# Optimization experiments

Measured on AMD Instinct MI355X. Metric: run time of the kernel, lower is better.

## Reference

```python
import jax, jax.numpy as jnp
from jax import lax

D_MODEL = 1024
BATCH = 2
SEQ = 16384
DEPTH = 1
DEC_BATCH = 32
DEC_SEQ = 32
PAST_LEN = 4096

CHUNK = 64
BAND_CHUNKS = 8
ATT_BAND = BAND_CHUNKS * CHUNK
A_HEADS = 8
A_DH = 64
A_WIDTH = A_HEADS * A_DH
M_HEADS = 4
M_DH = 128
M_WIDTH = M_HEADS * M_DH
D_MIX = A_WIDTH + M_WIDTH
REL_CLIP = 128
N_REL = 2 * REL_CLIP + 1
CONV_W = 4
D_FF = 2816
EPS = 1e-6
NEG = -1e30

OFF_AK = A_WIDTH
OFF_AV = 2 * A_WIDTH
OFF_MQK = 3 * A_WIDTH
OFF_MV = OFF_MQK + 2 * M_WIDTH
OFF_MO = OFF_MV + M_WIDTH
OFF_MG = OFF_MO + M_WIDTH
D_IN = OFF_MG + 2 * M_HEADS


def rmsnorm(x, g):
    xf = x.astype(jnp.float32)
    y = xf * lax.rsqrt(jnp.mean(xf * xf, axis=-1, keepdims=True) + EPS)
    return (y * g.astype(jnp.float32)).astype(x.dtype)


def head_rmsnorm(x, g, n_heads):
    B, L, W = x.shape
    y = rmsnorm(x.reshape(B, L, n_heads, W // n_heads), g.reshape(n_heads, W // n_heads))
    return y.reshape(B, L, W)


def ffn_half(x, g, w1, w3, w2):
    h = rmsnorm(x, g)
    return x + 0.5 * ((jax.nn.silu(h @ w1) * (h @ w3)) @ w2)


def causal_conv(u, buf, w, b):
    L = u.shape[1]
    full = jnp.concatenate([buf.astype(u.dtype), u], axis=1)
    y = b
    for j in range(CONV_W):
        y = y + full[:, j:j + L] * w[j]
    return y, full[:, full.shape[1] - (CONV_W - 1):]


def mixer_inputs(h, w_in, conv_w, conv_b, gate_bias, conv_buf):
    f32 = jnp.float32
    B, L = h.shape[:2]
    z = h @ w_in
    aq = z[..., :OFF_AK].reshape(B, L, A_HEADS, A_DH)
    ak = z[..., OFF_AK:OFF_AV].reshape(B, L, A_HEADS, A_DH)
    av = z[..., OFF_AV:OFF_MQK].reshape(B, L, A_HEADS, A_DH)
    qk, new_buf = causal_conv(z[..., OFF_MQK:OFF_MV], conv_buf, conv_w, conv_b)
    qk = jax.nn.silu(qk)
    to_heads = lambda t: t.reshape(B, L, M_HEADS, M_DH).transpose(0, 2, 1, 3).astype(f32)
    mq = to_heads(qk[..., :M_WIDTH])
    mk = to_heads(qk[..., M_WIDTH:]) * (M_DH ** -0.5)
    mv = to_heads(z[..., OFF_MV:OFF_MO])
    og = jax.nn.sigmoid(z[..., OFF_MO:OFF_MG])
    g = z[..., OFF_MG:D_IN].astype(f32) + gate_bias.astype(f32)
    ig = g[..., :M_HEADS].transpose(0, 2, 1)
    lf = jax.nn.log_sigmoid(g[..., M_HEADS:]).transpose(0, 2, 1)
    return (aq, ak, av), (mq, mk, mv, ig, lf), og, new_buf


def band_attention(q, k, v, qpos, kpos, kvalid, rel_bias):
    s = jnp.einsum('bqhd,bkhd->bhqk', q, k).astype(jnp.float32) * (A_DH ** -0.5)
    idx = jnp.clip(qpos[:, None] - kpos[None, :], -REL_CLIP, REL_CLIP) + REL_CLIP
    s = s + rel_bias[:, idx].astype(jnp.float32)[None]
    s = jnp.where(kvalid[None, None, None, :], s, NEG)
    p = jax.nn.softmax(s, axis=-1).astype(v.dtype)
    return jnp.einsum('bhqk,bkhd->bqhd', p, v)


def attn_prompt(q, k, v, rel_bias):
    B, S = q.shape[:2]
    nc = S // CHUNK
    pad = ((0, 0), (ATT_BAND, 0), (0, 0), (0, 0))
    kp = jnp.pad(k, pad)
    vp = jnp.pad(v, pad)
    qc = jnp.moveaxis(q.reshape(B, nc, CHUNK, A_HEADS, A_DH), 1, 0)
    band = ATT_BAND + CHUNK

    def one_chunk(args):
        c, qb = args
        start = c * CHUNK
        kb = lax.dynamic_slice_in_dim(kp, start, band, axis=1)
        vb = lax.dynamic_slice_in_dim(vp, start, band, axis=1)
        qpos = start + jnp.arange(CHUNK)
        kpos = start - ATT_BAND + jnp.arange(band)
        return band_attention(qb, kb, vb, qpos, kpos, kpos >= 0, rel_bias)

    out = lax.map(one_chunk, (jnp.arange(nc), qc))
    return jnp.moveaxis(out, 0, 1).reshape(B, S, A_WIDTH)


def attn_sample(q, k, v, ck, cv, rel_bias):
    Lc, T = ck.shape[1], q.shape[1]
    kk = jnp.concatenate([ck.astype(k.dtype), k], axis=1)
    vv = jnp.concatenate([cv.astype(v.dtype), v], axis=1)
    qpos = PAST_LEN + jnp.arange(T)
    kpos = PAST_LEN - Lc + jnp.arange(Lc + T)
    out = band_attention(q, kk, vv, qpos, kpos, jnp.ones((Lc + T,), bool), rel_bias)
    return out.reshape(q.shape[0], T, A_WIDTH)


def mlstm_chunk(carry, inp):
    C, n, m = carry
    q, k, v, ig, lf = inp
    L = q.shape[2]
    b = jnp.cumsum(lf, axis=-1)
    causal = jnp.tril(jnp.ones((L, L), bool))
    D = jnp.where(causal, b[..., :, None] - b[..., None, :] + ig[..., None, :], -jnp.inf)
    inter = b + m[..., None]
    mt = jnp.maximum(inter, jnp.max(D, axis=-1))
    Dw = jnp.exp(D - mt[..., None])
    iw = jnp.exp(inter - mt)
    s = jnp.einsum('bhtd,bhsd->bhts', q, k) * Dw
    num = iw[..., None] * jnp.einsum('bhtd,bhde->bhte', q, C) + jnp.einsum('bhts,bhse->bhte', s, v)
    den = iw * jnp.einsum('bhtd,bhd->bht', q, n) + jnp.sum(s, axis=-1)
    h = num / jnp.maximum(jnp.abs(den), jnp.exp(-mt))[..., None]
    bL = b[..., -1]
    m_new = mt[..., -1]
    wk = jnp.exp(bL[..., None] - b + ig - m_new[..., None])
    decay = jnp.exp(bL + m - m_new)
    C_new = decay[..., None, None] * C + jnp.einsum('bhs,bhsd,bhse->bhde', wk, k, v)
    n_new = decay[..., None] * n + jnp.einsum('bhs,bhsd->bhd', wk, k)
    return (C_new, n_new, m_new), h


def mlstm_prompt(mq, mk, mv, ig, lf):
    B, H, S, _ = mq.shape
    nc = S // CHUNK
    to_chunks = lambda t: jnp.moveaxis(t.reshape((B, H, nc, CHUNK) + t.shape[3:]), 2, 0)
    f32 = jnp.float32
    init = (jnp.zeros((B, H, M_DH, M_DH), f32), jnp.zeros((B, H, M_DH), f32), jnp.zeros((B, H), f32))
    carry, hs = lax.scan(mlstm_chunk, init, (to_chunks(mq), to_chunks(mk), to_chunks(mv), to_chunks(ig), to_chunks(lf)))
    h = jnp.moveaxis(hs, 0, 2).reshape(B, H, S, M_DH)
    return h, carry


def mixer_output(a_out, m_h, og, norm_m, w_out):
    B, L = a_out.shape[:2]
    m_h = m_h.transpose(0, 2, 1, 3).reshape(B, L, M_WIDTH).astype(a_out.dtype) * og
    m_h = head_rmsnorm(m_h, norm_m, M_HEADS)
    return jnp.concatenate([a_out, m_h], axis=-1) @ w_out


def setup_inputs(seed: int = 0) -> dict:
    key = jax.random.key(seed)
    ks = iter(jax.random.split(key, 40))
    f32 = jnp.float32

    def nrm(shape, scale):
        return jax.random.normal(next(ks), shape, f32) * scale

    def gain(shape):
        return 1.0 + nrm(shape, 0.02)

    att_cache = min(ATT_BAND, PAST_LEN)
    x_prompt = nrm((BATCH, SEQ, D_MODEL), 1.0)
    x_sample = nrm((DEC_BATCH, DEC_SEQ, D_MODEL), 1.0)
    cache_attn_k = nrm((DEPTH, DEC_BATCH, att_cache, A_HEADS, A_DH), 1.0)
    cache_attn_v = nrm((DEPTH, DEC_BATCH, att_cache, A_HEADS, A_DH), 1.0)
    state_mlstm_C = nrm((DEPTH, DEC_BATCH, M_HEADS, M_DH, M_DH), 0.3)
    state_mlstm_n = nrm((DEPTH, DEC_BATCH, M_HEADS, M_DH), 1.0)
    state_mlstm_m = nrm((DEPTH, DEC_BATCH, M_HEADS), 0.5)
    state_mlstm_conv = nrm((DEPTH, DEC_BATCH, CONV_W - 1, 2 * M_WIDTH), 1.0)
    fbias = jnp.linspace(3.0, 6.0, M_HEADS).astype(f32)
    gate_bias = jnp.concatenate([nrm((DEPTH, M_HEADS), 0.1), fbias + nrm((DEPTH, M_HEADS), 0.1)], axis=-1)
    return {
        'x_prompt': x_prompt,
        'x_sample': x_sample,
        'cache_attn_k': cache_attn_k,
        'cache_attn_v': cache_attn_v,
        'state_mlstm_C': state_mlstm_C,
        'state_mlstm_n': state_mlstm_n,
        'state_mlstm_m': state_mlstm_m,
        'state_mlstm_conv': state_mlstm_conv,
        'norm_ffn1': gain((DEPTH, D_MODEL)),
        'w1_ffn1': nrm((DEPTH, D_MODEL, D_FF), D_MODEL ** -0.5),
        'w3_ffn1': nrm((DEPTH, D_MODEL, D_FF), D_MODEL ** -0.5),
        'w2_ffn1': nrm((DEPTH, D_FF, D_MODEL), D_FF ** -0.5),
        'norm_mix': gain((DEPTH, D_MODEL)),
        'w_in': nrm((DEPTH, D_MODEL, D_IN), D_MODEL ** -0.5),
        'conv_w': nrm((DEPTH, CONV_W, 2 * M_WIDTH), CONV_W ** -0.5),
        'conv_b': nrm((DEPTH, 2 * M_WIDTH), 0.02),
        'gate_bias': gate_bias,
        'rel_bias': nrm((DEPTH, A_HEADS, N_REL), 0.2),
        'norm_mlstm_out': gain((DEPTH, M_WIDTH)),
        'w_out': nrm((DEPTH, D_MIX, D_MODEL), D_MIX ** -0.5),
        'norm_ffn2': gain((DEPTH, D_MODEL)),
        'w1_ffn2': nrm((DEPTH, D_MODEL, D_FF), D_MODEL ** -0.5),
        'w3_ffn2': nrm((DEPTH, D_MODEL, D_FF), D_MODEL ** -0.5),
        'w2_ffn2': nrm((DEPTH, D_FF, D_MODEL), D_FF ** -0.5),
        'norm_final': gain((D_MODEL,)),
    }


def reference(x_prompt, x_sample, cache_attn_k, cache_attn_v, state_mlstm_C, state_mlstm_n,
              state_mlstm_m, state_mlstm_conv, norm_ffn1, w1_ffn1, w3_ffn1, w2_ffn1,
              norm_mix, w_in, conv_w, conv_b, gate_bias, rel_bias, norm_mlstm_out, w_out,
              norm_ffn2, w1_ffn2, w3_ffn2, w2_ffn2, norm_final):
    f32 = jnp.float32
    B, S = x_prompt.shape[:2]
    keep = min(ATT_BAND, S)
    xp, xs = x_prompt, x_sample
    kp_l, vp_l, Cp_l, np_l, mp_l, cp_l = [], [], [], [], [], []
    ks_l, vs_l, Cs_l, ns_l, ms_l, cs_l = [], [], [], [], [], []
    for l in range(DEPTH):
        xp = ffn_half(xp, norm_ffn1[l], w1_ffn1[l], w3_ffn1[l], w2_ffn1[l])
        xs = ffn_half(xs, norm_ffn1[l], w1_ffn1[l], w3_ffn1[l], w2_ffn1[l])

        zero_buf = jnp.zeros((B, CONV_W - 1, 2 * M_WIDTH), xp.dtype)
        (aq, ak, av), mins, og, buf = mixer_inputs(rmsnorm(xp, norm_mix[l]), w_in[l], conv_w[l],
                                                   conv_b[l], gate_bias[l], zero_buf)
        a_out = attn_prompt(aq, ak, av, rel_bias[l])
        m_h, (C, n, m) = mlstm_prompt(*mins)
        xp = xp + mixer_output(a_out, m_h, og, norm_mlstm_out[l], w_out[l])
        kp_l.append(ak[:, S - keep:])
        vp_l.append(av[:, S - keep:])
        Cp_l.append(C)
        np_l.append(n)
        mp_l.append(m)
        cp_l.append(buf)

        (aq, ak, av), mins, og, buf = mixer_inputs(rmsnorm(xs, norm_mix[l]), w_in[l], conv_w[l],
                                                   conv_b[l], gate_bias[l], state_mlstm_conv[l])
        a_out = attn_sample(aq, ak, av, cache_attn_k[l], cache_attn_v[l], rel_bias[l])
        carry0 = (state_mlstm_C[l].astype(f32), state_mlstm_n[l].astype(f32), state_mlstm_m[l].astype(f32))
        (C, n, m), m_h = mlstm_chunk(carry0, mins)
        xs = xs + mixer_output(a_out, m_h, og, norm_mlstm_out[l], w_out[l])
        ks_l.append(ak)
        vs_l.append(av)
        Cs_l.append(C)
        ns_l.append(n)
        ms_l.append(m)
        cs_l.append(buf)

        xp = ffn_half(xp, norm_ffn2[l], w1_ffn2[l], w3_ffn2[l], w2_ffn2[l])
        xs = ffn_half(xs, norm_ffn2[l], w1_ffn2[l], w3_ffn2[l], w2_ffn2[l])

    y_prompt = rmsnorm(xp, norm_final)
    y_sample = rmsnorm(xs, norm_final)
    return (y_prompt, y_sample,
            jnp.stack(kp_l), jnp.stack(vp_l), jnp.stack(Cp_l), jnp.stack(np_l), jnp.stack(mp_l), jnp.stack(cp_l),
            jnp.stack(ks_l), jnp.stack(vs_l), jnp.stack(Cs_l), jnp.stack(ns_l), jnp.stack(ms_l), jnp.stack(cs_l))
```

## Files before the change

kernel.hip:

```cpp
#include <hip/hip_runtime.h>
#include <hip/hip_cooperative_groups.h>
#include <cstdio>
#include <cstdint>
namespace cg = cooperative_groups;
namespace pg8 {
#define PG8_LAS __attribute__((address_space(3)))
typedef unsigned short bf16_t;
typedef short bf16x8 __attribute__((ext_vector_type(8)));
typedef float f32x4 __attribute__((ext_vector_type(4)));
typedef unsigned u32x4 __attribute__((ext_vector_type(4)));
typedef unsigned u32x2 __attribute__((ext_vector_type(2)));
constexpr int BM = 256, BK = 64, HALF = 128, HTB = HALF * BK * 2  , STAGE_BYTES = 8 * HTB, NXCD = 8, WGM = 8;

__host__ __device__ __forceinline__ int lds_byte(int r, int c) { const int st = (r >> 4) * 2 + (c >> 5), rr = r & 15, cc = c & 31, ob = rr * 64 + cc * 2; return st * 1024 + (ob ^ (((ob >> 9) & 1) << 5)); }
__host__ __device__ __forceinline__ void stage_rc(int b, int& R, int& C) { const int st = b / 1024, sb = b % 1024, swz = sb ^ (((sb >> 9) & 1) << 5); R = (st >> 1) * 16 + swz / 64; C = (st & 1) * 32 + (swz % 64) / 2; }
__host__ __device__ __forceinline__ int perm32(int rho) { const int n = rho >> 4, i = rho & 15; return 8 * (i >> 2) + 4 * n + (i & 3); }

struct Unit { int pm, pn, k0, nt, kp; };
struct Gemm { const bf16_t* A; const bf16_t* Bt; int M, N, K; };

struct StaticOrder {
    int nM, nN, nwg, G, c, ntK;
    __host__ __device__ void init(int M, int N, int G_, int c_, int K_) { nM = M / BM; nN = N / BM; nwg = nM * nN; G = G_; c = c_; ntK = K_ / BK; }
    __host__ __device__ bool next(int i, Unit& u) const {
// ... 495 lines not shown
        const float rstd = 1.0f / sqrtf(s * (1.0f / DM) + 1e-6f);
#pragma unroll
        for (int j = 0; j < 4; ++j) v[j] = v[j] * rstd * g[j];
#pragma unroll
        for (int j = 0; j < 4; ++j) { u32x2 w; w.x = pk2(v[j].x, v[j].y); w.y = pk2(v[j].z, v[j].w); ((u32x2*)(H + (size_t)m * DM))[lane + 64 * j] = w; }
        if (MODE == 1) {
            float a8[8];
#pragma unroll
            for (int q = 0; q < 8; ++q) a8[q] = 0.f;
#pragma unroll
            for (int j = 0; j < 4; ++j)
#pragma unroll
                for (int i = 0; i < 4; ++i) { const LAS f32x4* wp = (const LAS f32x4*)(gwl + ((j * 4 + i) * 64 + lane) * 8); const f32x4 w0 = wp[0], w1 = wp[1]; const float xv = v[j][i];
                    a8[0] += xv * w0.x; a8[1] += xv * w0.y; a8[2] += xv * w0.z; a8[3] += xv * w0.w; a8[4] += xv * w1.x; a8[5] += xv * w1.y; a8[6] += xv * w1.z; a8[7] += xv * w1.w; }
#pragma unroll
            for (int q = 0; q < 8; ++q) a8[q] = wave_sum(a8[q]);
            float val = a8[0];
#pragma unroll
            for (int q = 1; q < 8; ++q) val = (lane == q) ? a8[q] : val;
            if (lane < 8) { val += gbias[lane]; if (lane >= 4) val = log_sigmoid(val); G[(size_t)m * 8 + lane] = val; }
        }
    }
}

#define ATT_LOADK(kf, kb_) do { const int kb__ = (kb_); \
        if (kb__ < nkb_cache) { \
            const float* kp = ck + ((size_t)(cb * 512 + kb__ * 32 + r32) * 8 + h) * 64 + hi * 8; \
            _Pragma("unroll") for (int ds = 0; ds < 4; ++ds) { const f32x4 a = *(const f32x4*)(kp + ds * 16), b = *(const f32x4*)(kp + ds * 16 + 4); \
                u32x4 p; p.x = pk2(a.x, a.y); p.y = pk2(a.z, a.w); p.z = pk2(b.x, b.y); p.w = pk2(b.z, b.w); kf[ds] = __builtin_bit_cast(bf16x8, p); } \
        } else { \
            const int kr = krow0 + (kb__ - nkb_cache) * 32; \
            _Pragma("unroll") for (int ds = 0; ds < 4; ++ds) kf[ds] = *(const bf16x8*)(KF + ((((size_t)(kr >> 5) * 8 + h) * 4 + ds) * 64 + lane) * 8); \
        } } while (0)
#define ATT_LOADV(vf, kb_) do { const int kb__ = (kb_); \
        if (kb__ < nkb_cache) { \
            _Pragma("unroll") for (int db = 0; db < 2; ++db) _Pragma("unroll") for (int ks = 0; ks < 2; ++ks) { float t8[8]; \
                _Pragma("unroll") for (int j = 0; j < 8; ++j) { const int key = kb__ * 32 + 16 * ks + 8 * (j >> 2) + 4 * hi + (j & 3); t8[j] = cv[((size_t)(cb * 512 + key) * 8 + h) * 64 + db * 32 + r32]; } \
                vf[db][ks] = pack8f(t8); } \
        } else { \
            const int kr = krow0 + (kb__ - nkb_cache) * 32; \
            _Pragma("unroll") for (int db = 0; db < 2; ++db) _Pragma("unroll") for (int ks = 0; ks < 2; ++ks) vf[db][ks] = *(const bf16x8*)(VT + ((((((size_t)(kr >> 5) * 8 + h) * 2 + db) * 2 + ks) * 64 + lane) * 8)); \
        } } while (0)
__device__ __forceinline__ float xh_max(float v) { auto rr = __builtin_amdgcn_permlane32_swap(__float_as_uint(v), __float_as_uint(v), false, false); return fmaxf(__uint_as_float(rr[0]), __uint_as_float(rr[1])); }
__device__ __forceinline__ float xh_sum(float v) { auto rr = __builtin_amdgcn_permlane32_swap(__float_as_uint(v), __float_as_uint(v), false, false); return __uint_as_float(rr[0]) + __uint_as_float(rr[1]); }
#define ATT_QK(st, kf) do { _Pragma("unroll") for (int qb = 0; qb < NQB; ++qb) { \
            _Pragma("unroll") for (int r = 0; r < 16; ++r) st[qb][r] = 0.f; \
            _Pragma("unroll") for (int ds = 0; ds < 4; ++ds) st[qb] = MFMA32(kf[ds], qf[qb][ds], st[qb]); } } while (0)
#define ATT_SM_PV(st, vf, kb_) do { const int kposb = kpos0 + (kb_) * 32; \
        _Pragma("unroll") for (int qb = 0; qb < NQB; ++qb) { \
            const int qposb = qpos0 + qb * 32; \
            float bm = -1e30f; \
            if (qposb - kposb - 31 >= 128) { const float bias = rb[256]; \
                _Pragma("unroll") for (int r = 0; r < 16; ++r) { st[qb][r] = st[qb][r] * C2 + bias; bm = fmaxf(bm, st[qb][r]); } \
            } else { const int dq = qposb + r32 - kposb; \
                _Pragma("unroll") for (int r = 0; r < 16; ++r) { int d = dq - crow(r, hi); d = d < -128 ? -128 : (d > 128 ? 128 : d); st[qb][r] = st[qb][r] * C2 + rb[d + 128]; bm = fmaxf(bm, st[qb][r]); } \
            } \
            bm = xh_max(bm); \
            const float mnew = fmaxf(mrun[qb], bm), f = __builtin_amdgcn_exp2f(mrun[qb] - mnew); \
            float ps = 0.f; float p[16]; \
            _Pragma("unroll") for (int r = 0; r < 16; ++r) { p[r] = __builtin_amdgcn_exp2f(st[qb][r] - mnew); ps += p[r]; } \
            lrun[qb] = lrun[qb] * f + ps; mrun[qb] = mnew; \
            _Pragma("unroll") for (int db = 0; db < 2; ++db) _Pragma("unroll") for (int r = 0; r < 16; ++r) O[qb][db][r] *= f; \
            const bf16x8 p0 = pack8f(p), p1 = pack8f(p + 8); \
            _Pragma("unroll") for (int db = 0; db < 2; ++db) { O[qb][db] = MFMA32(vf[db][0], p0, O[qb][db]); O[qb][db] = MFMA32(vf[db][1], p1, O[qb][db]); } \
        } } while (0)
template <int NQB>
__device__ __forceinline__ void attn_unit(const bf16* Z, const bf16* KF, const bf16* VT, const float* ck, const float* cv, bf16* MIX, const LAS float* rb,
                                          int h, int qrow0, int krow0, int nkb_cache, int nkb_new, int cb, int qpos0, int kpos0, int lane) {
    const int r32 = lane & 31, hi = lane >> 5; constexpr float C2 = 0.125f * 1.4426950408889634f;
    bf16x8 qf[NQB][4];
#pragma unroll
    for (int qb = 0; qb < NQB; ++qb)
#pragma unroll
        for (int ds = 0; ds < 4; ++ds) qf[qb][ds] = *(const bf16x8*)(Z + (size_t)(qrow0 + qb * 32 + r32) * NZ + h * 64 + ds * 16 + hi * 8);
    float mrun[NQB], lrun[NQB]; f32x16 O[NQB][2];
#pragma unroll
    for (int qb = 0; qb < NQB; ++qb) { mrun[qb] = -1e30f; lrun[qb] = 0.f;
#pragma unroll
        for (int db = 0; db < 2; ++db)
#pragma unroll
            for (int r = 0; r < 16; ++r) O[qb][db][r] = 0.f; }
    const int nkb = nkb_cache + nkb_new;
    bf16x8 kfA[4], kfB[4], vf[2][2]; f32x16 st[NQB];
    if constexpr (NQB == 1) {
        bf16x8 vfB[2][2];
        ATT_LOADK(kfA, 0); ATT_LOADV(vf, 0);
        for (int kb = 0; kb < nkb; kb += 2) {
            if (kb + 1 < nkb) { ATT_LOADK(kfB, kb + 1); ATT_LOADV(vfB, kb + 1); }
            ATT_QK(st, kfA); ATT_SM_PV(st, vf, kb);
            if (kb + 1 < nkb) {
                if (kb + 2 < nkb) { ATT_LOADK(kfA, kb + 2); ATT_LOADV(vf, kb + 2); }
                ATT_QK(st, kfB); ATT_SM_PV(st, vfB, kb + 1); }
        }
    } else {
    ATT_LOADK(kfA, 0);
    for (int kb = 0; kb < nkb; kb += 2) {
        ATT_LOADV(vf, kb);
        if (kb + 1 < nkb) ATT_LOADK(kfB, kb + 1);
        ATT_QK(st, kfA); ATT_SM_PV(st, vf, kb);
        if (kb + 1 < nkb) { ATT_LOADV(vf, kb + 1);
            if (kb + 2 < nkb) ATT_LOADK(kfA, kb + 2);
            ATT_QK(st, kfB); ATT_SM_PV(st, vf, kb + 1); }
    }
    }
#pragma unroll
    for (int qb = 0; qb < NQB; ++qb) {
        const float lt = xh_sum(lrun[qb]); const float inv = 1.0f / lt;
        bf16* op = MIX + (size_t)(qrow0 + qb * 32 + r32) * DM + h * 64 + 4 * hi;
#pragma unroll
        for (int db = 0; db < 2; ++db)
#pragma unroll
            for (int a = 0; a < 4; ++a) { u32x2 w; w.x = pk2(O[qb][db][4 * a] * inv, O[qb][db][4 * a + 1] * inv); w.y = pk2(O[qb][db][4 * a + 2] * inv, O[qb][db][4 * a + 3] * inv);
                *(u32x2*)(op + db * 32 + 8 * a) = w; }
    }
}
#undef ATT_LOADK
#undef ATT_LOADV
#undef ATT_QK
#undef ATT_SM_PV

constexpr int VT_LD = 72;
__device__ __forceinline__ int tix(int row, int col) { return row * VT_LD + ((((col >> 3) ^ (row >> 3)) & 7) << 3) + (col & 7); }
constexpr int ML_WK = 16384, ML_VT = ML_WK + 128 * VT_LD * 2, ML_F = ML_VT + 128 * VT_LD * 2;
__device__ __forceinline__ void unit_gates(const float* G, int row0, int L, int h, int lane, float& b, float& g, float& bL, float& Gmax) {
    const bool valid = lane < L;
    const float ig = valid ? G[(size_t)(row0 + lane) * 8 + h] : 0.f, lf = valid ? G[(size_t)(row0 + lane) * 8 + 4 + h] : 0.f;
    b = lf;
#pragma unroll
    for (int o = 1; o < 64; o <<= 1) { const float x = __shfl_up(b, o); if (lane >= o) b += x; }
    g = valid ? ig - b : -1e30f;
    Gmax = wave_max(g);
    bL = __shfl(b, L - 1);
}
__device__ __forceinline__ void unit_decode(int u, int& row0, int& L, int& h, int& c, int& sb) {
    if (u < NU_P) { const int b = u >> 10; c = (u >> 2) & 255; h = u & 3; row0 = b * 16384 + c * 64; L = 64; sb = -1; }
    else { const int v = u - NU_P; sb = v >> 2; h = v & 3; c = 0; row0 = TP + sb * 32; L = 32; }
}
constexpr int ML_GATE = 57344;
__device__ __forceinline__ void mlstm_m1_phase(const Ptrs& P, LAS unsigned char* lds, int tid, int wave, int lane, int G_) {
    unsigned char* ws = P.ws;
    const bf16* Z = (const bf16*)(ws + WS_BIG); const float* G = (const float*)(ws + WS_G);
    bf16* QC = (bf16*)(ws + WS_QC); bf16* KC = (bf16*)(ws + WS_KC); bf16* DC = (bf16*)(ws + WS_DC); float* DN = (float*)(ws + WS_DN); float* SC = (float*)(ws + WS_SC);
    LAS bf16* wkT = (LAS bf16*)(lds + ML_WK); LAS bf16* vT = (LAS bf16*)(lds + ML_VT); LAS float* gt = (LAS float*)(lds + ML_GATE);
    const int nun = (NU - (int)blockIdx.x + G_ - 1) / G_;
    for (int k = wave; k < nun; k += NWAVES) { const int u = blockIdx.x + k * G_; int row0, L, h, c, sb; unit_decode(u, row0, L, h, c, sb);
        float b, g, bL, Gm; unit_gates(G, row0, L, h, lane, b, g, bL, Gm); LAS float* sWk = gt + (k & 15) * 68; sWk[lane] = (lane < L) ? __expf(g - Gm) : 0.f;
        if (lane == 0) { SC[2 * u] = bL; SC[2 * u + 1] = Gm;
            if (sb >= 0) { const int chn = u - NU_P; const float m = P.in[6][chn], Mx = fmaxf(m, Gm); sWk[64] = __expf(m - Mx); sWk[65] = __expf(Gm - Mx); P.out[O_MS + chn] = bL + Mx; } } }
    const int cg = tid & 31; const bool isk = cg >= 16; const int s0 = tid >> 5; const int vg = tid & 15; const int sv0 = tid >> 4;
    u32x4 zr[4][4], vr[2];
#define M1_LOAD(uu) do { int row0_, L_, h_, c_, sb_; unit_decode((uu), row0_, L_, h_, c_, sb_); const int ch_ = (isk ? 512 : 0) + h_ * 128 + 8 * (cg & 15); const int nit_ = L_ >> 4; \
        _Pragma("unroll") for (int i = 0; i < 4; ++i) if (i < nit_) _Pragma("unroll") for (int j = 0; j < 4; ++j) { const int p = s0 + 16 * i - 3 + j; \
            if (p >= 0 || c_ > 0) zr[i][j] = *(const u32x4*)(Z + (size_t)(row0_ + p) * NZ + 1024 + ch_); \
            else if (sb_ >= 0) { const float* sp = P.in[7] + ((size_t)sb_ * 3 + (3 + p)) * 1024 + ch_; const f32x4 a = *(const f32x4*)sp, b2 = *(const f32x4*)(sp + 4); \
                zr[i][j].x = pk2(a.x, a.y); zr[i][j].y = pk2(a.z, a.w); zr[i][j].z = pk2(b2.x, b2.y); zr[i][j].w = pk2(b2.z, b2.w); } \
            else zr[i][j] = (u32x4){0u, 0u, 0u, 0u}; } \
        _Pragma("unroll") for (int i = 0; i < 2; ++i) if (sv0 + 32 * i < L_) vr[i] = *(const u32x4*)(Z + (size_t)(row0_ + sv0 + 32 * i) * NZ + 2048 + h_ * 128 + 8 * vg); } while (0)
    if (nun > 0) M1_LOAD((int)blockIdx.x);
    __syncthreads();
    for (int k = 0; k < nun; ++k) { const int u = blockIdx.x + k * G_; int row0, L, h, c, sb; unit_decode(u, row0, L, h, c, sb);
        const int ch = (isk ? 512 : 0) + h * 128 + 8 * (cg & 15); const int nit = L >> 4; const LAS float* sWk = gt + (k & 15) * 68;
        f32x4 w[4][2], bb[2];
        { const float* cw = P.in[14]; const float* cbias = P.in[15];
#pragma unroll
          for (int j = 0; j < 4; ++j) { w[j][0] = *(const f32x4*)(cw + j * 1024 + ch); w[j][1] = *(const f32x4*)(cw + j * 1024 + ch + 4); }
          bb[0] = *(const f32x4*)(cbias + ch); bb[1] = *(const f32x4*)(cbias + ch + 4); }
#pragma unroll
        for (int i = 0; i < 2; ++i) if (sv0 + 32 * i < L) { const u32x4 r = vr[i]; LAS bf16* d = vT + tix(8 * vg, sv0 + 32 * i);
            d[0] = (bf16)(r.x & 0xffff); d[VT_LD] = (bf16)(r.x >> 16); d[2 * VT_LD] = (bf16)(r.y & 0xffff); d[3 * VT_LD] = (bf16)(r.y >> 16);
            d[4 * VT_LD] = (bf16)(r.z & 0xffff); d[5 * VT_LD] = (bf16)(r.z >> 16); d[6 * VT_LD] = (bf16)(r.w & 0xffff); d[7 * VT_LD] = (bf16)(r.w >> 16); }
#pragma unroll
        for (int i = 0; i < 4; ++i) if (i < nit) { const int s_ = s0 + 16 * i;
            float y[8];
#pragma unroll
            for (int e = 0; e < 4; ++e) { y[e] = bb[0][e]; y[4 + e] = bb[1][e]; }
#pragma unroll
            for (int j = 0; j < 4; ++j) { const u32x4 r = zr[i][j]; float x[8];
                x[0] = bflo(r.x); x[1] = bfhi(r.x); x[2] = bflo(r.y); x[3] = bfhi(r.y); x[4] = bflo(r.z); x[5] = bfhi(r.z); x[6] = bflo(r.w); x[7] = bfhi(r.w);
#pragma unroll
                for (int e = 0; e < 4; ++e) { y[e] += x[e] * w[j][0][e]; y[4 + e] += x[4 + e] * w[j][1][e]; } }
            const float sc = isk ? 0.08838834764831845f : 1.0f;
#pragma unroll
            for (int e = 0; e < 8; ++e) y[e] = silu(y[e]) * sc;
            u32x4 o; o.x = pk2(y[0], y[1]); o.y = pk2(y[2], y[3]); o.z = pk2(y[4], y[5]); o.w = pk2(y[6], y[7]);
            { const int d0 = 8 * (cg & 15), rw = row0 + s_; *(u32x4*)((isk ? KC : QC) + (((size_t)((rw >> 5) * 4 + h) * 8 + (d0 >> 4)) * 64 + ((d0 >> 3) & 1) * 32 + (rw & 31)) * 8) = o; }
            if (isk) { const float wk = sWk[s_];
#pragma unroll
                for (int e = 0; e < 8; ++e) wkT[tix(8 * (cg & 15) + e, s_)] = f2bf(y[e] * wk); }
        }
        __syncthreads();
        if (k + 1 < nun) M1_LOAD(u + G_);
        {
            const int r32 = lane & 31, hi = lane >> 5, eb = wave & 3, dp = wave >> 2; const int nks = L >> 4;
#pragma unroll
            for (int dbi = 0; dbi < 2; ++dbi) { const int db = dp * 2 + dbi; f32x16 acc;
#pragma unroll
                for (int r = 0; r < 16; ++r) acc[r] = 0.f;
#pragma unroll
                for (int ks = 0; ks < 4; ++ks) if (ks < nks) { const bf16x8 A = *(const LAS bf16x8*)(wkT + tix(db * 32 + r32, ks * 16 + hi * 8)), B = *(const LAS bf16x8*)(vT + tix(eb * 32 + r32, ks * 16 + hi * 8));
                    acc = MFMA32(A, B, acc); }
                if (sb < 0) {
#pragma unroll
                    for (int a = 0; a < 4; ++a) { u32x2 wv; wv.x = pk2(acc[4 * a], acc[4 * a + 1]); wv.y = pk2(acc[4 * a + 2], acc[4 * a + 3]);
                        *(u32x2*)(DC + ((((size_t)u * 4 + eb) * 8 + 2 * db + (a >> 1)) * 64 + (a & 1) * 32 + r32) * 8 + 4 * hi) = wv; } }
                else { const int chn = u - NU_P; const float dec = sWk[64], gn = sWk[65];
#pragma unroll
                    for (int r = 0; r < 16; ++r) { const size_t ci = (size_t)chn * 16384 + (db * 32 + crow(r, hi)) * 128 + eb * 32 + r32; P.out[O_CS + ci] = dec * P.in[4][ci] + gn * acc[r]; } } }
            if (tid < 128) { float sm = 0.f;
#pragma unroll
                for (int q = 0; q < 8; ++q) if (q * 8 < L) { const u32x4 r = *(const LAS u32x4*)(wkT + tix(tid, q * 8)); sm += (bflo(r.x) + bfhi(r.x)) + (bflo(r.y) + bfhi(r.y)) + (bflo(r.z) + bfhi(r.z)) + (bflo(r.w) + bfhi(r.w)); }
                if (sb < 0) DN[(size_t)u * 128 + tid] = sm; else { const int chn = u - NU_P; P.out[O_NS + chn * 128 + tid] = sWk[64] * P.in[5][chn * 128 + tid] + sWk[65] * sm; } }
        }
        __syncthreads();
    }
#undef M1_LOAD
}
__device__ __forceinline__ void mlstm_m2(const Ptrs& P, LAS unsigned char* lds, int tid, int wave, int lane, int G_) {
    unsigned char* ws = P.ws; float* out = P.out;
    bf16* DC = (bf16*)(ws + WS_DC); float* DN = (float*)(ws + WS_DN); const float* SC = (const float*)(ws + WS_SC); float* SM = (float*)(ws + WS_SC + 65536);
    LAS float* sDec = (LAS float*)lds;
    LAS float* sGn = (LAS float*)(lds + 8192);
    LAS float* sM = (LAS float*)(lds + 16384);
    {
        const int b = wave >> 2, h = wave & 3; float bL[4], Gm[4];
#pragma unroll
        for (int k = 0; k < 4; ++k) { const int u = b * 1024 + (4 * lane + k) * 4 + h; bL[k] = SC[2 * u]; Gm[k] = SC[2 * u + 1]; }
        float A = bL[0], D = Gm[0] + bL[0];
#pragma unroll
        for (int k = 1; k < 4; ++k) { D = fmaxf(D + bL[k], Gm[k] + bL[k]); A += bL[k]; }
#pragma unroll
        for (int o = 1; o < 64; o <<= 1) { const float Ap = __shfl_up(A, o), Dp = __shfl_up(D, o); if (lane >= o) { D = fmaxf(Dp + A, D); A = Ap + A; } }
        const float Ae = __shfl_up(A, 1), De = __shfl_up(D, 1);
        float m = lane ? fmaxf(Ae, De) : 0.f;
#pragma unroll
        for (int k = 0; k < 4; ++k) { const int c = 4 * lane + k; const float Mx = fmaxf(m, Gm[k]); sM[wave * 257 + c] = m; sDec[wave * 256 + c] = __expf(m - Mx); sGn[wave * 256 + c] = __expf(Gm[k] - Mx); m = bL[k] + Mx; }
        if (lane == 63) sM[wave * 257 + 256] = m;
    }
    __syncthreads();
    if (wave < 2) {
        for (int hv = ((int)blockIdx.x * 2 + wave) * 64 + lane; hv < 32768; hv += G_ * 128) { const int ch = hv >> 12, off = (hv & 4095) * 4, b = ch >> 2, h = ch & 3;
            bf16* p = DC + (size_t)(b * 1024 + h) * 16384 + off; float carry[4];
#pragma unroll
            for (int j = 0; j < 4; ++j) carry[j] = 0.f;
            for (int c = 0; c < 256; c += 32) { u32x2 x[32];
#pragma unroll
                for (int k = 0; k < 32; ++k) x[k] = *(const u32x2*)(p + (size_t)(c + k) * 65536);
#pragma unroll
                for (int k = 0; k < 32; ++k) { const float dec = sDec[ch * 256 + c + k], gn = sGn[ch * 256 + c + k];
                    u32x2 o; o.x = pk2(carry[0], carry[1]); o.y = pk2(carry[2], carry[3]);
                    *(u32x2*)(p + (size_t)(c + k) * 65536) = o;
                    carry[0] = dec * carry[0] + gn * bflo(x[k].x); carry[1] = dec * carry[1] + gn * bfhi(x[k].x); carry[2] = dec * carry[2] + gn * bflo(x[k].y); carry[3] = dec * carry[3] + gn * bfhi(x[k].y); } }
            const int pi = off >> 3, ee = (pi >> 9) * 32 + (pi & 31), dd = ((pi >> 6) & 7) * 16 + ((pi >> 5) & 1) * 8 + ((off >> 2) & 1) * 4;
#pragma unroll
            for (int j = 0; j < 4; ++j) out[O_CP + (size_t)ch * 16384 + (dd + j) * 128 + ee] = carry[j]; }
    } else if (wave == 3) {
        for (int i = blockIdx.x * 64 + lane; i < 1024; i += G_ * 64) { const int ch = i >> 7, d = i & 127, b = ch >> 2, h = ch & 3; float carry = 0.f;
            float* pn = DN + (size_t)(b * 1024 + h) * 128 + d;
            for (int c = 0; c < 256; c += 16) { float x[16];
#pragma unroll
                for (int k = 0; k < 16; ++k) x[k] = pn[(size_t)(c + k) * 512];
#pragma unroll
                for (int k = 0; k < 16; ++k) { pn[(size_t)(c + k) * 512] = carry; carry = sDec[ch * 256 + c + k] * carry + sGn[ch * 256 + c + k] * x[k]; } }
            out[O_NP + ch * 128 + d] = carry; }
    } else if (blockIdx.x == 0 && wave >= 4) {
        for (int i = tid - 256; i < NU_P; i += NTHR - 256) { const int b = i >> 10, c = (i >> 2) & 255, h = i & 3; SM[i] = sM[(b * 4 + h) * 257 + c]; }
        if (tid >= 256 && tid < 264) out[O_MP + tid - 256] = sM[(tid - 256) * 257 + 256];
    }
}
__device__ __forceinline__ void mlstm_m3_gates(const Ptrs& P, LAS unsigned char* lds, int wave, int lane, int G_) {
    unsigned char* ws = P.ws; const float* G = (const float*)(ws + WS_G); const float* DN = (const float*)(ws + WS_DN); const float* SM = (const float*)(ws + WS_SC + 65536);
    const int nun = (NU - (int)blockIdx.x + G_ - 1) / G_;
    for (int k = wave; k < nun; k += NWAVES) { const int u = blockIdx.x + k * G_; int row0, L, h, c, sb; unit_decode(u, row0, L, h, c, sb);
        LAS float* gtab = (LAS float*)(lds + ML_GATE) + (k & 15) * 384;
        const float* np_ = (sb < 0) ? DN + (size_t)u * 128 : P.in[5] + (size_t)(u - NU_P) * 128; const float n0 = np_[lane], n1 = np_[64 + lane];
        float b, g, bL, Gm; unit_gates(G, row0, L, h, lane, b, g, bL, Gm); const float mc = (sb < 0) ? SM[u] : P.in[6][u - NU_P];
        float Mx = g;
#pragma unroll
        for (int o = 1; o < 64; o <<= 1) { const float x = __shfl_up(Mx, o); if (lane >= o) Mx = fmaxf(Mx, x); }
        const float Mt = fmaxf(mc, Mx);
        gtab[lane] = g; gtab[64 + lane] = Mt; gtab[128 + lane] = __expf(mc - Mt); gtab[192 + lane] = __expf(-(b + Mt)); gtab[256 + lane] = n0; gtab[320 + lane] = n1; }
}
__device__ __forceinline__ void mlstm_m3_unit(const Ptrs& P, LAS unsigned char* lds, int u, int kslot, int tid, int wave, int lane) {
    unsigned char* ws = P.ws;
    const bf16* Z = (const bf16*)(ws + WS_BIG); const float* G = (const float*)(ws + WS_G);
    const bf16* QC = (const bf16*)(ws + WS_QC); const bf16* KC = (const bf16*)(ws + WS_KC); const bf16* DC = (const bf16*)(ws + WS_DC); const float* DN = (const float*)(ws + WS_DN);
    const float* SM = (const float*)(ws + WS_SC + 65536); bf16* MIX = (bf16*)(ws + WS_H);
    LAS bf16* vT = (LAS bf16*)(lds + ML_VT); LAS float* F = (LAS float*)(lds + ML_F);
    const LAS float* gtab = (const LAS float*)(lds + ML_GATE) + (kslot & 15) * 384;
    const LAS float* sg = gtab, *sMt = gtab + 64, *siw = gtab + 128, *semt = gtab + 192, *sN = gtab + 256; LAS float* sSS = F + 384;
    int row0, L, h, c, sb; unit_decode(u, row0, L, h, c, sb);
    const int r32 = lane & 31, hi = lane >> 5, eb = wave & 3, tb = wave >> 2; const bool active = tb * 32 < L; const int t = tb * 32 + r32;
    const int vg = tid & 15; const int sv0 = tid >> 4; u32x4 vr[2];
#pragma unroll
    for (int i = 0; i < 2; ++i) if (sv0 + 32 * i < L) vr[i] = *(const u32x4*)(Z + (size_t)(row0 + sv0 + 32 * i) * NZ + 2048 + h * 128 + 8 * vg);
    bf16x8 qf[8], Kf[2][8], Cf[8]; u32x2 og[4]; f32x4 gnm[4];
    if (active) {
#pragma unroll
        for (int ds = 0; ds < 8; ++ds) qf[ds] = *(const bf16x8*)(QC + (((size_t)(((row0 >> 5) + tb) * 4 + h) * 8 + ds) * 64 + lane) * 8);
#pragma unroll
        for (int ds = 0; ds < 8; ++ds) {
            if (sb < 0) Cf[ds] = *(const bf16x8*)(DC + ((((size_t)u * 4 + eb) * 8 + ds) * 64 + lane) * 8);
            else { const float* cp = P.in[4] + (size_t)(u - NU_P) * 16384 + (size_t)(ds * 16 + hi * 8) * 128 + eb * 32 + r32; float t8[8];
#pragma unroll
                for (int j = 0; j < 8; ++j) t8[j] = cp[j * 128];
                Cf[ds] = pack8f(t8); } }
#pragma unroll
        for (int sbk = 0; sbk < 2; ++sbk) if (sbk <= tb)
#pragma unroll
            for (int ds = 0; ds < 8; ++ds) Kf[sbk][ds] = *(const bf16x8*)(KC + (((size_t)(((row0 >> 5) + sbk) * 4 + h) * 8 + ds) * 64 + lane) * 8);
#pragma unroll
        for (int a = 0; a < 4; ++a) { og[a] = *(const u32x2*)(Z + (size_t)(row0 + t) * NZ + 2560 + h * 128 + eb * 32 + 8 * a + 4 * hi); gnm[a] = *(const f32x4*)(P.in[18] + h * 128 + eb * 32 + 4 * hi + 8 * a); }
    }
#pragma unroll
    for (int i = 0; i < 2; ++i) if (sv0 + 32 * i < L) { const u32x4 r = vr[i]; LAS bf16* d = vT + tix(8 * vg, sv0 + 32 * i);
        d[0] = (bf16)(r.x & 0xffff); d[VT_LD] = (bf16)(r.x >> 16); d[2 * VT_LD] = (bf16)(r.y & 0xffff); d[3 * VT_LD] = (bf16)(r.y >> 16);
        d[4 * VT_LD] = (bf16)(r.z & 0xffff); d[5 * VT_LD] = (bf16)(r.z >> 16); d[6 * VT_LD] = (bf16)(r.w & 0xffff); d[7 * VT_LD] = (bf16)(r.w >> 16); }
    __syncthreads();
    float val[16];
    if (active) {
        f32x16 acc;
#pragma unroll
        for (int r = 0; r < 16; ++r) acc[r] = 0.f;
#pragma unroll
        for (int ds = 0; ds < 8; ++ds) acc = MFMA32(Cf[ds], qf[ds], acc);
        const float iw = siw[t], Mt = sMt[t];
#pragma unroll
        for (int r = 0; r < 16; ++r) acc[r] *= iw;
        float qn = 0.f;
#pragma unroll
        for (int ds = 0; ds < 8; ++ds)
#pragma unroll
            for (int j = 0; j < 8; ++j) qn += bf2f((bf16)qf[ds][j]) * sN[ds * 16 + hi * 8 + j];
        qn = xh_sum(qn);
        float den = iw * qn;
#pragma unroll
        for (int sbk = 0; sbk < 2; ++sbk) if (sbk <= tb) {
            f32x16 st;
#pragma unroll
            for (int r = 0; r < 16; ++r) st[r] = 0.f;
#pragma unroll
            for (int ds = 0; ds < 8; ++ds) st = MFMA32(Kf[sbk][ds], qf[ds], st);
            float p[16]; float ps = 0.f;
#pragma unroll
            for (int r = 0; r < 16; ++r) { const int s_ = sbk * 32 + crow(r, hi); const float w = __expf(fminf(sg[s_] - Mt, 0.f)); p[r] = (s_ <= t) ? st[r] * w : 0.f; ps += p[r]; }
            ps = xh_sum(ps); den += ps;
            const bf16x8 p0 = pack8f(p), p1 = pack8f(p + 8);
            const int vrow = eb * 32 + r32;
            { const u32x2 lo = *(const LAS u32x2*)(vT + tix(vrow, sbk * 32 + 4 * hi)), hh = *(const LAS u32x2*)(vT + tix(vrow, sbk * 32 + 8 + 4 * hi)); u32x4 a; a.x = lo.x; a.y = lo.y; a.z = hh.x; a.w = hh.y; acc = MFMA32(__builtin_bit_cast(bf16x8, a), p0, acc); }
            { const u32x2 lo = *(const LAS u32x2*)(vT + tix(vrow, sbk * 32 + 16 + 4 * hi)), hh = *(const LAS u32x2*)(vT + tix(vrow, sbk * 32 + 24 + 4 * hi)); u32x4 a; a.x = lo.x; a.y = lo.y; a.z = hh.x; a.w = hh.y; acc = MFMA32(__builtin_bit_cast(bf16x8, a), p1, acc); }
// ... 98 lines not shown
    volatile LAS unsigned* bst = (volatile LAS unsigned*)(lds + LDS_BYTES - 64);
    if (tid < 16) bst[tid] = 0u;
    __syncthreads();
    XcdBarrier bar; bar.bar = (unsigned*)(ws + WS_CTL) + 4096; bar.x = 0; bar.st = nullptr;
    if (P.coop) bar = xcd_barrier_post((unsigned*)(ws + WS_CTL) + 4096, bst);
#define IN(k) (lo <= (k) && (k) < hi_)
#define SEAM(k) do { if (IN(k) && IN((k) + 1)) { if (P.coop == 2) cg::this_grid().sync(); else xcd_barrier(bar); } } while (0)

    if (IN(0)) { p0_weights(P, (LAS float*)(lds + wave * 16384), gw, NGW, lane, 0, 10752 - 4224, 4224, 8448);
        for (int i = blockIdx.x * NTHR + tid; i < TS * DM / 4; i += G_ * NTHR) { const f32x4 xv = ((const f32x4*)P.in[1])[i]; u32x2 w; w.x = pk2(xv.x, xv.y); w.y = pk2(xv.z, xv.w); ((u32x2*)(XS + (size_t)TP * DM))[i] = w; } rms_rows<0>(P.in[0], P.in[1], P.in[8], H, nullptr, nullptr, nullptr, nullptr, gw, NGW, lane, nullptr, 0, nullptr); }
    SEAM(0);
    if (IN(1)) { pg8::Gemm g{H, (const bf16*)(ws + WS_W13A), T, 2 * FF, DM}; pg8::StaticOrder S; S.init(T, 2 * FF, G_, (int)blockIdx.x, DM); pg8::EpiSwiGLU E{ACT, FF};
        pg8::gemm_phase<pg8::EpiSwiGLU, pg8::StaticOrder, true, true>(lds, g, S, E); }
    SEAM(1);
    if (IN(2)) { pg8::Gemm g{ACT, (const bf16*)(ws + WS_W2A), T, DM, FF}; pg8::TailOrder S; S.init(TP, TS, DM, G_, (int)blockIdx.x, FF, 11); pg8::EpiResIn E{P.in[0], P.in[1], XS, (float*)(ws + WS_QC)};
        pg8::gemm_phase<pg8::EpiResIn, pg8::TailOrder, true, true, true>(lds, g, S, E); }
    SEAM(2);
    if (IN(3)) {
        LAS float* gwl = (LAS float*)lds; const float* win = P.in[13];
        for (int i = tid; i < 8192; i += NTHR) { const int k = i >> 3, q = i & 7; const int l = (k & 255) >> 2, ii = k & 3, j = k >> 8; gwl[((j * 4 + ii) * 64 + l) * 8 + q] = win[(size_t)k * 3592 + 3584 + q]; }
        __syncthreads();
        rms_rows_b<1>(XS, P.in[12], H, gwl, P.in[16], Gt, gw, NGW, lane, (const float*)(ws + WS_QC), 11, nullptr);
        __syncthreads();
    }
    SEAM(3);
    if (IN(4)) {
        { pg8::Gemm g{H, (const bf16*)(ws + WS_WIN), T, NZ, DM}; pg8::StaticOrder S; S.init(T, NZ, G_, (int)blockIdx.x, DM); pg8::EpiZ E{Z, out + O_KP, out + O_KS, (bf16*)(ws + WS_KF)};
          pg8::gemm_phase<pg8::EpiZ, pg8::StaticOrder, true, true>(lds, g, S, E); }
        { pg8::Gemm g{(const bf16*)(ws + WS_WV), H, 512, T, DM}; pg8::StaticOrder S; S.init(512, T, G_, (int)((blockIdx.x + G_ - 48) % G_), DM); pg8::EpiVT E{VT, out + O_VP, out + O_VS};
          pg8::gemm_phase<pg8::EpiVT, pg8::StaticOrder, true, true>(lds, g, S, E); }
    }
    SEAM(4);
    if (IN(5)) {
        LAS float* rb = (LAS float*)lds; const float* rbg = P.in[17];
        for (int i = tid; i < 8 * 257; i += NTHR) rb[i] = rbg[i] * 1.4426950408889634f;
        __syncthreads();
        if (G_ == 256) {
            const int vcu = ((int)blockIdx.x & 7) * 32 + ((int)blockIdx.x >> 3); const int h = wave;
            const int b = vcu >> 7;
            for (int cc = 0; cc < 2; ++cc) { const int c = (vcu & 127) * 2 + cc; const int c0 = c > 8 ? c - 8 : 0;
                attn_unit<2>(Z, (const bf16*)(ws + WS_KF), VT, nullptr, nullptr, H, rb + h * 257, h, b * 16384 + c * 64, b * 16384 + c0 * 64, 0, (c - c0 + 1) * 2, 0, c * 64, c0 * 64, lane); }
        } else
        for (int u = gw + 256; u < 256 + 4096; u += NGW) {
            { const int v = u - 256, h = v & 7, c = (v >> 3) & 255, b = v >> 11; const int c0 = c > 8 ? c - 8 : 0;
                attn_unit<2>(Z, (const bf16*)(ws + WS_KF), VT, nullptr, nullptr, H, rb + h * 257, h, b * 16384 + c * 64, b * 16384 + c0 * 64, 0, (c - c0 + 1) * 2, 0, c * 64, c0 * 64, lane); }
        }
        __syncthreads();
    }
    if (IN(6)) {
        mlstm_m1_phase(P, lds, tid, wave, lane, G_);
        for (int i = blockIdx.x * NTHR + tid; i < 34 * 3 * 1024; i += G_ * NTHR) { const int ch = i & 1023, j = (i >> 10) % 3, b = i / 3072;
            if (b < 2) out[O_CVP + (size_t)(b * 3 + j) * 1024 + ch] = bf2f(Z[(size_t)(b * 16384 + 16381 + j) * NZ + 1024 + ch]);
            else out[O_CVS + (size_t)((b - 2) * 3 + j) * 1024 + ch] = bf2f(Z[(size_t)(TP + (b - 2) * 32 + 29 + j) * NZ + 1024 + ch]); }
    }
    SEAM(6);
    if (IN(7)) {
        LAS float* rb = (LAS float*)(lds + 32768); const float* rbg = P.in[17];
        for (int i = tid; i < 8 * 257; i += NTHR) rb[i] = rbg[i] * 1.4426950408889634f;
        mlstm_m2(P, lds, tid, wave, lane, G_);
        if (wave >= 3) p0_weights(P, (LAS float*)(lds + 49152 + (wave - 3) * 8448), (int)blockIdx.x * 5 + (wave - 3), G_ * 5, lane, 4224, 8448, 1 << 30, 1 << 30);
        if (wave >= 2) for (int u = blockIdx.x + G_ * (wave - 2); u < 256; u += G_ * 6) { const int b = u >> 3, h = u & 7;
            attn_unit<1>(Z, (const bf16*)(ws + WS_KF), VT, P.in[2], P.in[3], H, rb + h * 257, h, TP + b * 32, TP + b * 32, 16, 1, b, 4096, 3584, lane); }
    }
    SEAM(7);
    if (IN(8)) { mlstm_m3_gates(P, lds, wave, lane, G_); __syncthreads(); int kslot = 0; for (int u = blockIdx.x; u < NU; u += G_, ++kslot) mlstm_m3_unit(P, lds, u, kslot, tid, wave, lane); }
    SEAM(8);
    if (IN(9)) { pg8::Gemm g{H, (const bf16*)(ws + WS_WOUT), T, DM, DM}; pg8::TailOrder S; S.init(TP, TS, DM, G_, (int)blockIdx.x, DM, 4); pg8::EpiResB<2> E{XS, XS, (float*)(ws + WS_QC)};
        pg8::gemm_phase<pg8::EpiResB<2>, pg8::TailOrder, true, true>(lds, g, S, E); }
    SEAM(9);
    if (IN(10)) rms_rows_b<0>(XS, P.in[20], H, nullptr, nullptr, nullptr, gw, NGW, lane, (const float*)(ws + WS_QC), 4, XSAMP);
    SEAM(10);
    if (IN(11)) { pg8::Gemm g{H, (const bf16*)(ws + WS_W13B), T, 2 * FF, DM}; pg8::StaticOrder S; S.init(T, 2 * FF, G_, (int)blockIdx.x, DM); pg8::EpiSwiGLU E{ACT, FF};
        pg8::gemm_phase<pg8::EpiSwiGLU, pg8::StaticOrder, true, true>(lds, g, S, E); }
    SEAM(11);
    if (IN(12)) { pg8::Gemm g{ACT, (const bf16*)(ws + WS_W2B), T, DM, FF}; pg8::TailOrder S; S.init(TP, TS, DM, G_, (int)blockIdx.x, FF, 11); pg8::EpiResB<1> E{XS, H, (float*)(ws + WS_QC)};
        pg8::gemm_phase<pg8::EpiResB<1>, pg8::TailOrder, true, true, true>(lds, g, S, E); }
    SEAM(12);
    if (IN(13)) {
        const bf16* X3 = H; const float* slab = (const float*)(ws + WS_QC); float* Y = out + O_Y;
        f32x4 g[4];
#pragma unroll
        for (int j = 0; j < 4; ++j) g[j] = ((const f32x4*)P.in[24])[lane + 64 * j];
        u32x2 nb[4]; f32x4 nf[4];
#define FN_LOAD(mm) do { const int mm_ = (mm); if (mm_ < TP) { _Pragma("unroll") for (int j = 0; j < 4; ++j) nb[j] = ((const u32x2*)(X3 + (size_t)mm_ * DM))[lane + 64 * j]; } \
            else if (mm_ < T) { _Pragma("unroll") for (int j = 0; j < 4; ++j) nf[j] = ((const f32x4*)(XSAMP + (size_t)(mm_ - TP) * DM))[lane + 64 * j]; } } while (0)
        FN_LOAD(gw);
        for (int m = gw; m < T; m += NGW) { f32x4 v[4];
            if (m < TP) {
#pragma unroll
                for (int j = 0; j < 4; ++j) { v[j].x = bflo(nb[j].x); v[j].y = bfhi(nb[j].x); v[j].z = bflo(nb[j].y); v[j].w = bfhi(nb[j].y); } }
            else {
#pragma unroll
                for (int j = 0; j < 4; ++j) v[j] = nf[j]; }
            FN_LOAD(m + NGW);
            if (m >= TP) for (int kp = 0; kp < 11; ++kp) { const f32x4* sp = (const f32x4*)(slab + ((size_t)kp * 1024 + (m - TP)) * DM);
#pragma unroll
                for (int j = 0; j < 4; ++j) v[j] += sp[lane + 64 * j]; }
            float sq = 0.f;
#pragma unroll
            for (int j = 0; j < 4; ++j) sq += (v[j].x * v[j].x + v[j].y * v[j].y) + (v[j].z * v[j].z + v[j].w * v[j].w);
            sq = wave_sum(sq); const float rstd = 1.0f / sqrtf(sq * (1.0f / DM) + 1e-6f);
#pragma unroll
            for (int j = 0; j < 4; ++j) ((f32x4*)(Y + (size_t)m * DM))[lane + 64 * j] = v[j] * rstd * g[j]; }
#undef FN_LOAD
    }
#undef IN
#undef SEAM
}

#ifndef PROBE_PH
#define PROBE_PH -1
#define PROBE_REP 3
#endif
#ifndef N_LAUNCH_MODE
#define N_LAUNCH_MODE 0
#endif
extern "C" void kernel_launch(void* const* d_in, const int* in_sizes, int n_in, void* d_out, int out_size, void* d_ws, size_t ws_size, hipStream_t stream) {
    static int grid = 0;
    if (grid == 0) {
        if (n_in != 25 || out_size != (int)O_END || ws_size < WS_END) { fprintf(stderr, "kernel_launch: unexpected shapes n_in %d out %d ws %zu\n", n_in, out_size, ws_size); grid = -1; return; }
        int dev = 0, cus = 0, per_cu = 0;
        hipGetDevice(&dev); hipDeviceGetAttribute(&cus, hipDeviceAttributeMultiprocessorCount, dev);
        if (hipFuncSetAttribute((const void*)fwd_kernel, hipFuncAttributeMaxDynamicSharedMemorySize, LDS_BYTES) != hipSuccess) { fprintf(stderr, "kernel_launch: hipFuncSetAttribute failed\n"); grid = -1; return; }
        if (hipOccupancyMaxActiveBlocksPerMultiprocessor(&per_cu, (const void*)fwd_kernel, NTHR, LDS_BYTES) != hipSuccess || per_cu < 1) { fprintf(stderr, "kernel_launch: occupancy query says %d\n", per_cu); per_cu = 1; }
        (void)hipGetLastError();
        grid = cus * 1;
    }
    if (grid < 0) return;
    Ptrs p{};
    for (int i = 0; i < 25; ++i) p.in[i] = (const float*)d_in[i];
    p.out = (float*)d_out; p.ws = (unsigned char*)d_ws;
#if N_LAUNCH_MODE == 1
    for (int ph = 0; ph < 14; ++ph) { const int nrep = (ph == PROBE_PH) ? PROBE_REP : 1;
        for (int r = 0; r < nrep; ++r) { p.ph_lo = ph; p.ph_hi = ph + 1; p.coop = 0; hipLaunchKernelGGL(fwd_kernel, dim3(grid), dim3(NTHR), LDS_BYTES, stream, p); } }
#else
    if (hipMemsetAsync((char*)d_ws + WS_CTL, 0, CTL_BYTES, stream) != hipSuccess) { fprintf(stderr, "kernel_launch: memset failed\n"); return; }
    p.ph_lo = 0; p.ph_hi = 14; p.coop = 1;
    void* args[] = {&p};
    hipError_t e = hipLaunchCooperativeKernel((const void*)fwd_kernel, dim3(grid), dim3(NTHR), args, LDS_BYTES, stream);
    if (e != hipSuccess) fprintf(stderr, "kernel_launch: cooperative launch failed: %s (grid %d)\n", hipGetErrorString(e), grid);
#endif
}
```

Measured before the change: 1.836 ms.

## Stage conv weights in LDS, widen mLSTM prefix scan, nontemporal final norm I/O

Removes the separate NQB==1 double-buffered attention path, so every block count uses the generic loop. Copies the conv weights and biases into LDS once per block instead of reading them from global memory for every unit. Widens the C-state prefix scan to 8 elements per lane on a single wave, which frees waves for the other tasks. Marks the final RMSNorm loads and stores nontemporal. Using fewer waves for the scan cuts its parallelism, and the LDS table at offset 65536 could overlap other LDS use.

```diff
diff --git a/kernel.hip b/kernel.hip
--- a/kernel.hip
+++ b/kernel.hip
@@ -601,17 +601,6 @@
             for (int r = 0; r < 16; ++r) O[qb][db][r] = 0.f; }
     const int nkb = nkb_cache + nkb_new;
     bf16x8 kfA[4], kfB[4], vf[2][2]; f32x16 st[NQB];
-    if constexpr (NQB == 1) {
-        bf16x8 vfB[2][2];
-        ATT_LOADK(kfA, 0); ATT_LOADV(vf, 0);
-        for (int kb = 0; kb < nkb; kb += 2) {
-            if (kb + 1 < nkb) { ATT_LOADK(kfB, kb + 1); ATT_LOADV(vfB, kb + 1); }
-            ATT_QK(st, kfA); ATT_SM_PV(st, vf, kb);
-            if (kb + 1 < nkb) {
-                if (kb + 2 < nkb) { ATT_LOADK(kfA, kb + 2); ATT_LOADV(vf, kb + 2); }
-                ATT_QK(st, kfB); ATT_SM_PV(st, vfB, kb + 1); }
-        }
-    } else {
     ATT_LOADK(kfA, 0);
     for (int kb = 0; kb < nkb; kb += 2) {
         ATT_LOADV(vf, kb);
@@ -620,7 +609,6 @@
         if (kb + 1 < nkb) { ATT_LOADV(vf, kb + 1);
             if (kb + 2 < nkb) ATT_LOADK(kfA, kb + 2);
             ATT_QK(st, kfB); ATT_SM_PV(st, vf, kb + 1); }
-    }
     }
 #pragma unroll
     for (int qb = 0; qb < NQB; ++qb) {
@@ -676,14 +664,16 @@
             else zr[i][j] = (u32x4){0u, 0u, 0u, 0u}; } \
         _Pragma("unroll") for (int i = 0; i < 2; ++i) if (sv0 + 32 * i < L_) vr[i] = *(const u32x4*)(Z + (size_t)(row0_ + sv0 + 32 * i) * NZ + 2048 + h_ * 128 + 8 * vg); } while (0)
     if (nun > 0) M1_LOAD((int)blockIdx.x);
+    LAS float* ctab = (LAS float*)(lds + 65536);
+    for (int i = tid; i < 5120; i += NTHR) ctab[i] = i < 4096 ? P.in[14][i] : P.in[15][i - 4096];
     __syncthreads();
     for (int k = 0; k < nun; ++k) { const int u = blockIdx.x + k * G_; int row0, L, h, c, sb; unit_decode(u, row0, L, h, c, sb);
         const int ch = (isk ? 512 : 0) + h * 128 + 8 * (cg & 15); const int nit = L >> 4; const LAS float* sWk = gt + (k & 15) * 68;
         f32x4 w[4][2], bb[2];
-        { const float* cw = P.in[14]; const float* cbias = P.in[15];
-#pragma unroll
-          for (int j = 0; j < 4; ++j) { w[j][0] = *(const f32x4*)(cw + j * 1024 + ch); w[j][1] = *(const f32x4*)(cw + j * 1024 + ch + 4); }
-          bb[0] = *(const f32x4*)(cbias + ch); bb[1] = *(const f32x4*)(cbias + ch + 4); }
+        {
+#pragma unroll
+          for (int j = 0; j < 4; ++j) { w[j][0] = *(const LAS f32x4*)(ctab + j * 1024 + ch); w[j][1] = *(const LAS f32x4*)(ctab + j * 1024 + ch + 4); }
+          bb[0] = *(const LAS f32x4*)(ctab + 4096 + ch); bb[1] = *(const LAS f32x4*)(ctab + 4096 + ch + 4); }
 #pragma unroll
         for (int i = 0; i < 2; ++i) if (sv0 + 32 * i < L) { const u32x4 r = vr[i]; LAS bf16* d = vT + tix(8 * vg, sv0 + 32 * i);
             d[0] = (bf16)(r.x & 0xffff); d[VT_LD] = (bf16)(r.x >> 16); d[2 * VT_LD] = (bf16)(r.y & 0xffff); d[3 * VT_LD] = (bf16)(r.y >> 16);
@@ -756,23 +746,24 @@
         if (lane == 63) sM[wave * 257 + 256] = m;
     }
     __syncthreads();
-    if (wave < 2) {
-        for (int hv = ((int)blockIdx.x * 2 + wave) * 64 + lane; hv < 32768; hv += G_ * 128) { const int ch = hv >> 12, off = (hv & 4095) * 4, b = ch >> 2, h = ch & 3;
-            bf16* p = DC + (size_t)(b * 1024 + h) * 16384 + off; float carry[4];
-#pragma unroll
-            for (int j = 0; j < 4; ++j) carry[j] = 0.f;
-            for (int c = 0; c < 256; c += 32) { u32x2 x[32];
-#pragma unroll
-                for (int k = 0; k < 32; ++k) x[k] = *(const u32x2*)(p + (size_t)(c + k) * 65536);
-#pragma unroll
-                for (int k = 0; k < 32; ++k) { const float dec = sDec[ch * 256 + c + k], gn = sGn[ch * 256 + c + k];
-                    u32x2 o; o.x = pk2(carry[0], carry[1]); o.y = pk2(carry[2], carry[3]);
-                    *(u32x2*)(p + (size_t)(c + k) * 65536) = o;
-                    carry[0] = dec * carry[0] + gn * bflo(x[k].x); carry[1] = dec * carry[1] + gn * bfhi(x[k].x); carry[2] = dec * carry[2] + gn * bflo(x[k].y); carry[3] = dec * carry[3] + gn * bfhi(x[k].y); } }
-            const int pi = off >> 3, ee = (pi >> 9) * 32 + (pi & 31), dd = ((pi >> 6) & 7) * 16 + ((pi >> 5) & 1) * 8 + ((off >> 2) & 1) * 4;
-#pragma unroll
-            for (int j = 0; j < 4; ++j) out[O_CP + (size_t)ch * 16384 + (dd + j) * 128 + ee] = carry[j]; }
-    } else if (wave == 3) {
+    if (wave == 0) {
+        for (int v = blockIdx.x * 64 + lane; v < 16384; v += G_ * 64) { const int ch = v >> 11, off = (v & 2047) * 8, b = ch >> 2, h = ch & 3;
+            bf16* p = DC + (size_t)(b * 1024 + h) * 16384 + off; float carry[8];
+#pragma unroll
+            for (int j = 0; j < 8; ++j) carry[j] = 0.f;
+            for (int c = 0; c < 256; c += 16) { u32x4 x[16];
+#pragma unroll
+                for (int k = 0; k < 16; ++k) x[k] = *(const u32x4*)(p + (size_t)(c + k) * 65536);
+#pragma unroll
+                for (int k = 0; k < 16; ++k) { const float dec = sDec[ch * 256 + c + k], gn = sGn[ch * 256 + c + k];
+                    u32x4 o; o.x = pk2(carry[0], carry[1]); o.y = pk2(carry[2], carry[3]); o.z = pk2(carry[4], carry[5]); o.w = pk2(carry[6], carry[7]);
+                    *(u32x4*)(p + (size_t)(c + k) * 65536) = o;
+                    carry[0] = dec * carry[0] + gn * bflo(x[k].x); carry[1] = dec * carry[1] + gn * bfhi(x[k].x); carry[2] = dec * carry[2] + gn * bflo(x[k].y); carry[3] = dec * carry[3] + gn * bfhi(x[k].y);
+                    carry[4] = dec * carry[4] + gn * bflo(x[k].z); carry[5] = dec * carry[5] + gn * bfhi(x[k].z); carry[6] = dec * carry[6] + gn * bflo(x[k].w); carry[7] = dec * carry[7] + gn * bfhi(x[k].w); } }
+            const int pi = off >> 3, ee = (pi >> 9) * 32 + (pi & 31), dd = ((pi >> 6) & 7) * 16 + ((pi >> 5) & 1) * 8;
+#pragma unroll
+            for (int j = 0; j < 8; ++j) out[O_CP + (size_t)ch * 16384 + (dd + j) * 128 + ee] = carry[j]; }
+    } else if (wave == 1) {
         for (int i = blockIdx.x * 64 + lane; i < 1024; i += G_ * 64) { const int ch = i >> 7, d = i & 127, b = ch >> 2, h = ch & 3; float carry = 0.f;
             float* pn = DN + (size_t)(b * 1024 + h) * 128 + d;
             for (int c = 0; c < 256; c += 16) { float x[16];
@@ -781,9 +772,9 @@
 #pragma unroll
                 for (int k = 0; k < 16; ++k) { pn[(size_t)(c + k) * 512] = carry; carry = sDec[ch * 256 + c + k] * carry + sGn[ch * 256 + c + k] * x[k]; } }
             out[O_NP + ch * 128 + d] = carry; }
-    } else if (blockIdx.x == 0 && wave >= 4) {
-        for (int i = tid - 256; i < NU_P; i += NTHR - 256) { const int b = i >> 10, c = (i >> 2) & 255, h = i & 3; SM[i] = sM[(b * 4 + h) * 257 + c]; }
-        if (tid >= 256 && tid < 264) out[O_MP + tid - 256] = sM[(tid - 256) * 257 + 256];
+    } else if (blockIdx.x == 0) {
+        for (int i = tid - 128; i < NU_P; i += NTHR - 128) { const int b = i >> 10, c = (i >> 2) & 255, h = i & 3; SM[i] = sM[(b * 4 + h) * 257 + c]; }
+        if (tid >= 128 && tid < 136) out[O_MP + tid - 128] = sM[(tid - 128) * 257 + 256];
     }
 }
 __device__ __forceinline__ void mlstm_m3_gates(const Ptrs& P, LAS unsigned char* lds, int wave, int lane, int G_) {
@@ -1048,7 +1039,7 @@
 #pragma unroll
         for (int j = 0; j < 4; ++j) g[j] = ((const f32x4*)P.in[24])[lane + 64 * j];
         u32x2 nb[4]; f32x4 nf[4];
-#define FN_LOAD(mm) do { const int mm_ = (mm); if (mm_ < TP) { _Pragma("unroll") for (int j = 0; j < 4; ++j) nb[j] = ((const u32x2*)(X3 + (size_t)mm_ * DM))[lane + 64 * j]; } \
+#define FN_LOAD(mm) do { const int mm_ = (mm); if (mm_ < TP) { _Pragma("unroll") for (int j = 0; j < 4; ++j) nb[j] = __builtin_nontemporal_load(&((const u32x2*)(X3 + (size_t)mm_ * DM))[lane + 64 * j]); } \
             else if (mm_ < T) { _Pragma("unroll") for (int j = 0; j < 4; ++j) nf[j] = ((const f32x4*)(XSAMP + (size_t)(mm_ - TP) * DM))[lane + 64 * j]; } } while (0)
         FN_LOAD(gw);
         for (int m = gw; m < T; m += NGW) { f32x4 v[4];
@@ -1067,7 +1058,7 @@
             for (int j = 0; j < 4; ++j) sq += (v[j].x * v[j].x + v[j].y * v[j].y) + (v[j].z * v[j].z + v[j].w * v[j].w);
             sq = wave_sum(sq); const float rstd = 1.0f / sqrtf(sq * (1.0f / DM) + 1e-6f);
 #pragma unroll
-            for (int j = 0; j < 4; ++j) ((f32x4*)(Y + (size_t)m * DM))[lane + 64 * j] = v[j] * rstd * g[j]; }
+            for (int j = 0; j < 4; ++j) __builtin_nontemporal_store(v[j] * rstd * g[j], &((f32x4*)(Y + (size_t)m * DM))[lane + 64 * j]); }
 #undef FN_LOAD
     }
 #undef IN
```

Measured after the change: 1.805 ms. Within noise of the previous version (-1.7%).
